# Performance work log

Measured on AMD Instinct MI355X. Metric: run time of the kernel, lower is better.

The kernel has to match this reference:

```python
"""One layer of a bidirectional hybrid encoder trunk with parallel head groups.

Layer (pre-RMSNorm, plain residual adds):
  x = x + 1/2 * SwiGLU_1(RMSNorm(x))                      # macaron half-step FFN
  h = RMSNorm(x); z = h @ W_in                             # one combined input projection
  z -> [q | k | v | g] (retention head group) and [p] (pooling channel groups)
  retention: rotary q/k, bidirectional multi-scale decay, chunkwise recurrent form,
             per-head RMS norm, swish(g) output gate
  pooling  : 4 channel groups, centred mean over 2/4/8/16 positions minus self,
             per-group linear map, per-channel scale
  x = x + concat(retention, pooling) @ W_out               # one output projection
  x = x + 1/2 * SwiGLU_2(RMSNorm(x))                      # macaron half-step FFN
Final RMSNorm.

Inputs: x (BATCH, SEQ, D_MODEL) float32, positions (BATCH, SEQ) int32, per-layer
weights stacked over DEPTH. Output: (BATCH, SEQ, D_MODEL).
"""
import jax, jax.numpy as jnp
from jax import lax

D_MODEL = 4096
BATCH = 1
SEQ = 16384
DEPTH = 1

MIX_DIM = D_MODEL
RET_DIM = MIX_DIM // 2
POOL_DIM = MIX_DIM - RET_DIM
RET_HEADS = 8
RET_HEAD_DIM = RET_DIM // RET_HEADS
POOL_WINDOWS = (2, 4, 8, 16)
POOL_GROUPS = len(POOL_WINDOWS)
POOL_GROUP_DIM = POOL_DIM // POOL_GROUPS
PROJ_DIM = 4 * RET_DIM + POOL_DIM
D_FF = ((8 * D_MODEL // 3 + 255) // 256) * 256
CHUNK = 128
ROPE_BASE = 10000.0
EPS = 1e-6


def _rmsnorm(x, gain):
    xf = x.astype(jnp.float32)
    y = xf * lax.rsqrt(jnp.mean(xf * xf, axis=-1, keepdims=True) + EPS)
    return (y * gain.astype(jnp.float32)).astype(x.dtype)


def _swiglu(h, w_gate, w_up, w_down):
    return (jax.nn.silu(h @ w_gate) * (h @ w_up)) @ w_down


def _rotary(t, positions):
    d = t.shape[-1]
    freqs = 1.0 / (ROPE_BASE ** (jnp.arange(0, d, 2, dtype=jnp.float32) / d))
    ang = positions.astype(jnp.float32)[..., None] * freqs
    cos = jnp.cos(ang)[:, :, None, :]
    sin = jnp.sin(ang)[:, :, None, :]
    tf = t.astype(jnp.float32)
    t1, t2 = tf[..., : d // 2], tf[..., d // 2:]
    return jnp.concatenate([t1 * cos - t2 * sin, t1 * sin + t2 * cos], axis=-1)


def _retention_one_direction(q, k, v, log_gamma, include_diag):
    '''Chunkwise retention sum_{m<=n} gamma^(n-m) (q_n . k_m) v_m.
    q, k, v: (B, H, S, D) float32; log_gamma: (H,) float32 (negative).
    include_diag=False drops the m == n term.'''
    b, h, s, d = q.shape
    n_chunks = s // CHUNK

    def to_chunks(t):
        return t.reshape(b, h, n_chunks, CHUNK, t.shape[-1]).transpose(2, 0, 1, 3, 4)

    idx = jnp.arange(CHUNK, dtype=jnp.float32)
    rel = idx[:, None] - idx[None, :]
    mask = (rel >= 0) if include_diag else (rel > 0)
    lg = log_gamma[:, None, None]
    intra_decay = jnp.where(mask[None], jnp.exp(jnp.where(mask[None], rel[None], 0.0) * lg), 0.0)
    q_decay = jnp.exp((idx + 1.0)[None, :] * log_gamma[:, None])[..., None]
    k_decay = jnp.exp((CHUNK - 1.0 - idx)[None, :] * log_gamma[:, None])[..., None]
    chunk_decay = jnp.exp(CHUNK * log_gamma)[:, None, None]

    def step(state, qkv):
        qc, kc, vc = qkv
        scores = jnp.einsum('bhid,bhjd->bhij', qc, kc) * intra_decay
        inner = jnp.einsum('bhij,bhje->bhie', scores, vc)
        cross = jnp.einsum('bhid,bhde->bhie', qc * q_decay, state)
        state = state * chunk_decay + jnp.einsum('bhjd,bhje->bhde', kc * k_decay, vc)
        return state, inner + cross

    state0 = jnp.zeros((b, h, d, v.shape[-1]), jnp.float32)
    _, out = lax.scan(step, state0, (to_chunks(q), to_chunks(k), to_chunks(v)))
    return out.transpose(1, 2, 0, 3, 4).reshape(b, h, s, v.shape[-1])


def _bidirectional_retention(q, k, v, logit_fwd, logit_bwd):
    lg_f = jax.nn.log_sigmoid(logit_fwd.astype(jnp.float32))
    lg_b = jax.nn.log_sigmoid(logit_bwd.astype(jnp.float32))
    out_f = _retention_one_direction(q, k, v, lg_f, True)
    flip = lambda t: t[:, :, ::-1]
    out_b = flip(_retention_one_direction(flip(q), flip(k), flip(v), lg_b, False))
    return out_f + out_b


def _centred_mean_minus_self(p, window):
    b, s, c = p.shape
    cs = jnp.concatenate([jnp.zeros((b, 1, c), p.dtype), jnp.cumsum(p, axis=1)], axis=1)
    lo = window // 2
    hi = window - 1 - lo
    n = jnp.arange(s)
    start = jnp.clip(n - lo, 0, s)
    end = jnp.clip(n + hi + 1, 0, s)
    total = cs[:, end] - cs[:, start]
    count = (end - start).astype(p.dtype)
    return total / count[None, :, None] - p


def setup_inputs(seed: int = 0) -> dict:
    key = jax.random.key(seed)
    ks = jax.random.split(key, 24)
    f32 = jnp.float32

    def nrm(k, shape, fan_in):
        return jax.random.normal(k, shape, f32) * (fan_in ** -0.5)

    def gain(k, shape):
        return 1.0 + 0.02 * jax.random.normal(k, shape, f32)

    hh = jnp.arange(RET_HEADS, dtype=f32)
    gamma = 1.0 - jnp.exp2(-5.0 - hh)
    base_logit = jnp.log(gamma) - jnp.log1p(-gamma)

    x = jax.random.normal(ks[0], (BATCH, SEQ, D_MODEL), f32)
    positions = jnp.broadcast_to(jnp.arange(SEQ, dtype=jnp.int32)[None, :], (BATCH, SEQ))
    return {
        'x': x,
        'positions': positions,
        'ffn1_norm': gain(ks[1], (DEPTH, D_MODEL)),
        'ffn1_w_gate': nrm(ks[2], (DEPTH, D_MODEL, D_FF), D_MODEL),
        'ffn1_w_up': nrm(ks[3], (DEPTH, D_MODEL, D_FF), D_MODEL),
        'ffn1_w_down': nrm(ks[4], (DEPTH, D_FF, D_MODEL), D_FF),
        'mix_norm': gain(ks[5], (DEPTH, D_MODEL)),
        'w_in': nrm(ks[6], (DEPTH, D_MODEL, PROJ_DIM), D_MODEL),
        'ret_decay_fwd': base_logit[None] + 0.1 * jax.random.normal(ks[7], (DEPTH, RET_HEADS), f32),
        'ret_decay_bwd': base_logit[None] + 0.1 * jax.random.normal(ks[8], (DEPTH, RET_HEADS), f32),
        'ret_head_norm': gain(ks[9], (DEPTH, RET_DIM)),
        'pool_w': nrm(ks[10], (DEPTH, POOL_GROUPS, POOL_GROUP_DIM, POOL_GROUP_DIM), POOL_GROUP_DIM),
        'pool_scale': gain(ks[11], (DEPTH, POOL_DIM)),
        'w_out': nrm(ks[12], (DEPTH, MIX_DIM, D_MODEL), MIX_DIM),
        'ffn2_norm': gain(ks[13], (DEPTH, D_MODEL)),
        'ffn2_w_gate': nrm(ks[14], (DEPTH, D_MODEL, D_FF), D_MODEL),
        'ffn2_w_up': nrm(ks[15], (DEPTH, D_MODEL, D_FF), D_MODEL),
        'ffn2_w_down': nrm(ks[16], (DEPTH, D_FF, D_MODEL), D_FF),
        'final_norm': gain(ks[17], (D_MODEL,)),
    }


def reference(x, positions, ffn1_norm, ffn1_w_gate, ffn1_w_up, ffn1_w_down, mix_norm, w_in,
              ret_decay_fwd, ret_decay_bwd, ret_head_norm, pool_w, pool_scale, w_out,
              ffn2_norm, ffn2_w_gate, ffn2_w_up, ffn2_w_down, final_norm):
    b, s, _ = x.shape
    for layer in range(DEPTH):
        x = x + 0.5 * _swiglu(_rmsnorm(x, ffn1_norm[layer]), ffn1_w_gate[layer],
                              ffn1_w_up[layer], ffn1_w_down[layer])

        h = _rmsnorm(x, mix_norm[layer])
        z = h @ w_in[layer]
        q, k, v, g, p = jnp.split(z, [RET_DIM, 2 * RET_DIM, 3 * RET_DIM, 4 * RET_DIM], axis=-1)

        q = _rotary(q.reshape(b, s, RET_HEADS, RET_HEAD_DIM), positions)
        k = _rotary(k.reshape(b, s, RET_HEADS, RET_HEAD_DIM), positions) * (RET_HEAD_DIM ** -0.5)
        v = v.reshape(b, s, RET_HEADS, RET_HEAD_DIM).astype(jnp.float32)
        ret = _bidirectional_retention(q.transpose(0, 2, 1, 3), k.transpose(0, 2, 1, 3),
                                       v.transpose(0, 2, 1, 3),
                                       ret_decay_fwd[layer], ret_decay_bwd[layer])
        ret = ret.transpose(0, 2, 1, 3)
        ret = ret * lax.rsqrt(jnp.mean(ret * ret, axis=-1, keepdims=True) + EPS)
        ret = ret.reshape(b, s, RET_DIM) * ret_head_norm[layer].astype(jnp.float32)
        ret = (ret * jax.nn.silu(g.astype(jnp.float32))).astype(x.dtype)

        pf = p.astype(jnp.float32).reshape(b, s, POOL_GROUPS, POOL_GROUP_DIM)
        pooled = jnp.stack([_centred_mean_minus_self(pf[:, :, gi], w)
                            for gi, w in enumerate(POOL_WINDOWS)], axis=2)
        pool_out = jnp.einsum('bsgc,gcd->bsgd', pooled, pool_w[layer].astype(jnp.float32))
        pool_out = (pool_out.reshape(b, s, POOL_DIM) * pool_scale[layer].astype(jnp.float32)).astype(x.dtype)

        x = x + jnp.concatenate([ret, pool_out], axis=-1) @ w_out[layer]

        x = x + 0.5 * _swiglu(_rmsnorm(x, ffn2_norm[layer]), ffn2_w_gate[layer],
                              ffn2_w_up[layer], ffn2_w_down[layer])
    return _rmsnorm(x, final_norm)
```

## Files before the change

kernel.hip:

```cpp
#include <hip/hip_runtime.h>
#include <cstdio>
#include <cstdint>

namespace pg8 {
#define PG8_LAS __attribute__((address_space(3)))
typedef unsigned short bf16_t;
typedef short bf16x8 __attribute__((ext_vector_type(8)));
typedef float f32x4 __attribute__((ext_vector_type(4)));
typedef unsigned u32x4 __attribute__((ext_vector_type(4)));
constexpr int BM = 256, BK = 64, HALF = 128, HTB = HALF * BK * 2  , STAGE_BYTES = 8 * HTB, NXCD = 8, WGM = 8;

__host__ __device__ __forceinline__ int lds_byte(int r, int c) { const int st = (r >> 4) * 2 + (c >> 5), rr = r & 15, cc = c & 31, ob = rr * 64 + cc * 2; return st * 1024 + (ob ^ (((ob >> 9) & 1) << 5)); }
__host__ __device__ __forceinline__ void stage_rc(int b, int& R, int& C) { const int st = b / 1024, sb = b % 1024, swz = sb ^ (((sb >> 9) & 1) << 5); R = (st >> 1) * 16 + swz / 64; C = (st & 1) * 32 + (swz % 64) / 2; }
__host__ __device__ __forceinline__ int perm32(int rho) { const int n = rho >> 4, i = rho & 15; return 8 * (i >> 2) + 4 * n + (i & 3); }

struct Unit { int pm, pn, z; };
struct Gemm { const bf16_t* A; const bf16_t* Bt; int lda, ldb, K; };

struct SchedGrid {
    int nM, nN, nwg, G, c; size_t astep, bstep;
    __device__ __forceinline__ void init(int nM_, int nN_, int G_, int c_, int lda, int ldb) { nM = nM_; nN = nN_; nwg = nM * nN; G = G_; c = c_; astep = (size_t)BM * lda * 2; bstep = (size_t)BM * ldb * 2; }
    __device__ __forceinline__ bool next(int i, Unit& u) const {
        const long L = (long)i * G + c; if (L >= nwg) return false;
        int wgid = (int)L; { const int q = nwg / NXCD, r = nwg % NXCD, xcd = wgid % NXCD, off = wgid / NXCD; wgid = (xcd < r ? xcd * (q + 1) : r * (q + 1) + (xcd - r) * q) + off; }
        const int nig = WGM * nN, gid = wgid / nig, fm = gid * WGM, gsz = (nM - fm) < WGM ? (nM - fm) : WGM;
        u.pm = fm + ((wgid % nig) % gsz); u.pn = (wgid % nig) / gsz; u.z = 0; return true;
    }
    __device__ __forceinline__ size_t a_off(const Unit& u) const { return (size_t)u.pm * astep; }
    __device__ __forceinline__ size_t b_off(const Unit& u) const { return (size_t)u.pn * bstep; }
};

__device__ __forceinline__ unsigned cvt_pk_bf16(float lo, float hi) { unsigned r; asm volatile("v_cvt_pk_bf16_f32 %0, %1, %2" : "=v"(r) : "v"(lo), "v"(hi)); return r; }

template <class Epi, class Sched>
__device__ __forceinline__ void gemm_phase(PG8_LAS unsigned char* lds, const Gemm g, const Sched& S, const Epi& E) {
    const int tid = threadIdx.x, wid = __builtin_amdgcn_readfirstlane(tid >> 6), lane = tid & 63, wr = wid >> 2, wc = wid & 3, fr = lane & 15, fq = lane >> 4;
    int nt = g.K / BK; asm volatile("" : "+s"(nt));
    unsigned voffA[2], voffB[2];
#pragma unroll
    for (int i = 0; i < 2; ++i) { int R, C; stage_rc(tid * 16 + i * 8192, R, C); const int Rb = (R & ~31) + perm32(R & 31);
        voffA[i] = (unsigned)(R * g.lda + C) * 2u; voffB[i] = (unsigned)(Rb * g.ldb + C) * 2u; }
    const size_t kstep = (size_t)(BK * 2);
    const size_t hstepA = (size_t)HALF * g.lda * 2, hstepB = (size_t)HALF * g.ldb * 2;
    const unsigned ldsw = (unsigned)wid * 1024u;
    const int aoff = lds_byte(wr * 64 + fr, fq * 8), boff = lds_byte(wc * 32 + fr, fq * 8);
#define PG8_SA(b, h) (((b) * 2 + (h)) * HTB)
#define PG8_SB(b, h) ((4 + (b) * 2 + (h)) * HTB)
#define PG8_STAGE(bufoff, gbase, voff) do { _Pragma("unroll") for (int _i = 0; _i < 2; ++_i) \
        __builtin_amdgcn_global_load_lds((const unsigned*)((const char*)(gbase) + (voff)[_i]), (PG8_LAS unsigned*)(lds + (bufoff) + ldsw + _i * 8192), 16, 0, 0); } while (0)
#define PG8_LDA(dst, b, h) do { _Pragma("unroll") for (int m = 0; m < 4; ++m) _Pragma("unroll") for (int k = 0; k < 2; ++k) dst[m][k] = *(const PG8_LAS bf16x8*)(lds + PG8_SA(b, h) + aoff + m * 2048 + k * 1024); } while (0)
#define PG8_LDB(dst, b, h) do { _Pragma("unroll") for (int n = 0; n < 2; ++n) _Pragma("unroll") for (int k = 0; k < 2; ++k) dst[n][k] = *(const PG8_LAS bf16x8*)(lds + PG8_SB(b, h) + boff + n * 2048 + k * 1024); } while (0)
#define PG8_MMA(ai, bj, At, Bt) do { __builtin_amdgcn_s_setprio(1); _Pragma("unroll") for (int m = 0; m < 4; ++m) _Pragma("unroll") for (int n = 0; n < 2; ++n) _Pragma("unroll") for (int k = 0; k < 2; ++k) \
        acc[ai][bj][m][n] = __builtin_amdgcn_mfma_f32_16x16x32_bf16(Bt[n][k], At[m][k], acc[ai][bj][m][n], 0, 0, 0); __builtin_amdgcn_s_setprio(0); } while (0)
#define PG8_WAIT_V(n) asm volatile("s_waitcnt vmcnt(" #n ")" ::: "memory")
#define PG8_WAIT_L(n) asm volatile("s_waitcnt lgkmcnt(" #n ")" ::: "memory")
#define PG8_BAR __builtin_amdgcn_s_barrier()
#define PG8_SCHED __builtin_amdgcn_sched_barrier(0)
    Unit cur, nxt; int ui = 0;
    if (!S.next(0, cur)) return;
    f32x4 acc[2][2][4][2];
#pragma unroll
    for (int a = 0; a < 2; ++a)
#pragma unroll
        for (int b = 0; b < 2; ++b)
#pragma unroll
            for (int m = 0; m < 4; ++m)
#pragma unroll
                for (int n = 0; n < 2; ++n) acc[a][b][m][n] = (f32x4){0.f, 0.f, 0.f, 0.f};
    bf16x8 At[4][2], B0[2][2], B1[2][2];
    const char* cA = (const char*)g.A + S.a_off(cur); const char* cB = (const char*)g.Bt + S.b_off(cur);
    PG8_STAGE(PG8_SB(0, 0), cB, voffB); PG8_STAGE(PG8_SB(0, 1), cB + hstepB, voffB); PG8_STAGE(PG8_SA(0, 0), cA, voffA); PG8_STAGE(PG8_SA(0, 1), cA + hstepA, voffA);
    if (wr == 1) PG8_BAR;
    PG8_WAIT_V(2); PG8_BAR;
    PG8_STAGE(PG8_SB(1, 0), cB + kstep, voffB); PG8_STAGE(PG8_SA(1, 0), cA + kstep, voffA); PG8_STAGE(PG8_SB(1, 1), cB + hstepB + kstep, voffB);
    PG8_WAIT_V(6); PG8_BAR;
    for (;;) {
        const bool has_next = S.next(ui + 1, nxt);
        const char* nA = has_next ? (const char*)g.A + S.a_off(nxt) : cA; const char* nB = has_next ? (const char*)g.Bt + S.b_off(nxt) : cB;
        for (int t = 0; t < nt; t += 2) {
            const bool last = (t == nt - 2);
            const char* a1 = cA + (size_t)(t + 1) * kstep;
            const char* a2 = last ? nA : cA + (size_t)(t + 2) * kstep; const char* b2 = last ? nB : cB + (size_t)(t + 2) * kstep;
            const char* a3 = a2 + kstep; const char* b3 = b2 + kstep;
            PG8_LDB(B0, 0, 0); PG8_LDB(B1, 0, 1); PG8_SCHED; PG8_LDA(At, 0, 0); PG8_STAGE(PG8_SA(1, 1), a1 + hstepA, voffA);
            PG8_WAIT_V(8); PG8_WAIT_L(0); PG8_BAR; PG8_MMA(0, 0, At, B0); PG8_MMA(0, 1, At, B1); PG8_BAR; PG8_SCHED;
            PG8_LDA(At, 0, 1); PG8_STAGE(PG8_SB(0, 0), b2, voffB); PG8_STAGE(PG8_SB(0, 1), b2 + hstepB, voffB); PG8_STAGE(PG8_SA(0, 0), a2, voffA);
            PG8_WAIT_V(8); PG8_WAIT_L(0); PG8_BAR; PG8_MMA(1, 0, At, B0); PG8_MMA(1, 1, At, B1); PG8_BAR; PG8_SCHED;
            PG8_LDB(B0, 1, 0); PG8_LDB(B1, 1, 1); PG8_SCHED; PG8_LDA(At, 1, 0); PG8_STAGE(PG8_SA(0, 1), a2 + hstepA, voffA);
            PG8_WAIT_V(8); PG8_WAIT_L(0); PG8_BAR; PG8_MMA(0, 0, At, B0); PG8_MMA(0, 1, At, B1); PG8_BAR; PG8_SCHED;
            PG8_LDA(At, 1, 1); PG8_STAGE(PG8_SB(1, 0), b3, voffB); PG8_STAGE(PG8_SB(1, 1), b3 + hstepB, voffB); PG8_STAGE(PG8_SA(1, 0), a3, voffA);
            PG8_WAIT_V(8); PG8_WAIT_L(0); PG8_BAR; PG8_MMA(1, 0, At, B0); PG8_MMA(1, 1, At, B1); PG8_BAR; PG8_SCHED;
        }
        if (wr == 0) PG8_BAR;
        { int fr2 = fr, fq2 = fq; asm volatile("" : "+v"(fr2), "+v"(fq2));
          E(acc, cur, wr, wc, fr2, fq2); }
        if (!has_next) break;
#pragma unroll
        for (int a = 0; a < 2; ++a)
#pragma unroll
            for (int b = 0; b < 2; ++b)
#pragma unroll
                for (int m = 0; m < 4; ++m)
#pragma unroll
                    for (int n = 0; n < 2; ++n) acc[a][b][m][n] = (f32x4){0.f, 0.f, 0.f, 0.f};
        cur = nxt; cA = nA; cB = nB; ++ui;
        if (wr == 1) PG8_BAR;
    }
    PG8_WAIT_V(0);
// ... 98 lines not shown
    nloc = mine > 0u ? mine : 1u; nx = cnt > 0u ? cnt : 1u;
}
__device__ __forceinline__ void xcd_barrier(const XcdBarrier& b) {
    asm volatile("s_waitcnt vmcnt(0)" ::: "memory");
    __syncthreads();
    if (threadIdx.x == 0) {
        unsigned* bar = b.bar;
        __builtin_amdgcn_s_waitcnt(0);
        unsigned nloc = b.st[0], nx = b.st[1];
        if (nloc == 0u) { xcd_barrier_complete(bar, b.x, nloc, nx); b.st[0] = nloc; b.st[1] = nx; }
        const unsigned old = xb_add(&bar[XB_XSUB(b.x)], 1u);
        const unsigned gen = old / nloc;
        if (old + 1u == (gen + 1u) * nloc) {
            __builtin_amdgcn_fence(__ATOMIC_RELEASE, "agent");
            asm volatile("s_waitcnt vmcnt(0)" ::: "memory");
            const unsigned og = xb_add(&bar[XB_TOP], 1u);
            const unsigned tg = og / nx;
            if (og + 1u == (tg + 1u) * nx) xb_add(&bar[XB_TOPGEN], 1u);
            else XB_SPIN(xb_ld(&bar[XB_TOPGEN]) == tg, bar);
            __builtin_amdgcn_fence(__ATOMIC_ACQUIRE, "agent");
            xb_add(&bar[XB_XGEN(b.x)], 1u);
            asm volatile("s_waitcnt vmcnt(0)" ::: "memory");
        } else {
            XB_SPIN(xb_ld(&bar[XB_XGEN(b.x)]) == gen, bar);
            __builtin_amdgcn_fence(__ATOMIC_ACQUIRE, "agent");
            asm volatile("s_waitcnt vmcnt(0)" ::: "memory");
        }
    }
    __syncthreads();
}

using pg8::Unit;
typedef pg8::f32x4 accv;

__device__ __forceinline__ v4u pack8(const accv& v0, const accv& v1) { v4u w; w.x = pk2(v0[0], v0[1]); w.y = pk2(v0[2], v0[3]); w.z = pk2(v1[0], v1[1]); w.w = pk2(v1[2], v1[3]); return w; }

struct EpiGateUp {
    static constexpr bool PERM = true;
    const float* rowsq; bf16* act;
    __device__ __forceinline__ void operator()(const accv (&acc)[2][2][4][2], const Unit& u, int wr, int wc, int fr, int fq) const {
        const int row0 = u.pm * 256 + wr * 64 + fr, col0 = u.pn * 128 + wc * 32 + 8 * fq;
#pragma unroll
        for (int ai = 0; ai < 2; ++ai)
#pragma unroll
            for (int m = 0; m < 4; ++m) { const int row = row0 + ai * 128 + m * 16; const float rs = 1.0f / sqrtf(rowsq[row] * (1.0f / DM) + EPS);
                accv o[2];
#pragma unroll
                for (int n = 0; n < 2; ++n)
#pragma unroll
                    for (int j = 0; j < 4; ++j) { const float g = acc[ai][0][m][n][j] * rs, up = acc[ai][1][m][n][j] * rs; o[n][j] = silu_f(g) * up; }
                *(v4u*)(act + (size_t)row * FF + col0) = pack8(o[0], o[1]); }
    }
};

__device__ __forceinline__ void unpack8(const v4u& w, accv& a, accv& b) { a[0] = bf2f(w.x & 0xffffu); a[1] = bf2f(w.x >> 16); a[2] = bf2f(w.y & 0xffffu); a[3] = bf2f(w.y >> 16);
    b[0] = bf2f(w.z & 0xffffu); b[1] = bf2f(w.z >> 16); b[2] = bf2f(w.w & 0xffffu); b[3] = bf2f(w.w >> 16); }
struct EpiResid {
    static constexpr bool PERM = true;
    bf16* xs; float* rowsq; float scale;
    __device__ __forceinline__ void operator()(const accv (&acc)[2][2][4][2], const Unit& u, int wr, int wc, int fr, int fq) const {
        const int row0 = u.pm * 256 + wr * 64 + fr, col0 = u.pn * 256 + wc * 32 + 8 * fq;
        v4u xo[2][4][2];
#pragma unroll
        for (int ai = 0; ai < 2; ++ai)
#pragma unroll
            for (int m = 0; m < 4; ++m)
#pragma unroll
                for (int bj = 0; bj < 2; ++bj) xo[ai][m][bj] = *(const v4u*)(xs + (size_t)(row0 + ai * 128 + m * 16) * DM + col0 + bj * 128);
        asm volatile("" ::: "memory");
#pragma unroll
        for (int ai = 0; ai < 2; ++ai)
#pragma unroll
            for (int m = 0; m < 4; ++m) { const int row = row0 + ai * 128 + m * 16; const size_t off = (size_t)row * DM + col0; float ss = 0.f;
#pragma unroll
                for (int bj = 0; bj < 2; ++bj) { accv v0, v1; unpack8(xo[ai][m][bj], v0, v1);
                    v0 = v0 + acc[ai][bj][m][0] * scale; v1 = v1 + acc[ai][bj][m][1] * scale;
                    ss += (v0[0] * v0[0] + v0[1] * v0[1]) + (v0[2] * v0[2] + v0[3] * v0[3]) + (v1[0] * v1[0] + v1[1] * v1[1]) + (v1[2] * v1[2] + v1[3] * v1[3]);
                    *(v4u*)(xs + off + bj * 128) = pack8(v0, v1); }
                ss += __shfl_xor(ss, 16); ss += __shfl_xor(ss, 32);
                if (fq == 0) atomicAdd(rowsq + row, ss); }
    }
};

struct EpiZ {
    static constexpr bool PERM = true;
    const float* rowsq; const float* cs; const float* l2tab;
    bf16 *qrow, *krow, *kdt, *gs, *pb, *acat, *bcat;
    __device__ __forceinline__ void operator()(const accv (&acc)[2][2][4][2], const Unit& u, int wr, int wc, int fr, int fq) const {
        const int type = u.pn >> 3, h = u.pn & 7, c = u.pm;
        const int i0 = wr * 64 + fr, d1 = wc * 32 + 8 * fq;
        if (type <= 1) {
            const float l2a = l2tab[h], l2b = l2tab[8 + h];
#pragma unroll
            for (int ai = 0; ai < 2; ++ai)
#pragma unroll
                for (int m = 0; m < 4; ++m) { const int i = i0 + ai * 128 + m * 16, s = c * 256 + i;
                    const float rs = 1.0f / sqrtf(rowsq[s] * (1.0f / DM) + EPS);
                    const accv c0 = *(const accv*)(cs + (size_t)s * 128 + d1), c1 = *(const accv*)(cs + (size_t)s * 128 + d1 + 4);
                    const accv s0 = *(const accv*)(cs + (size_t)S_ * 128 + (size_t)s * 128 + d1), s1 = *(const accv*)(cs + (size_t)S_ * 128 + (size_t)s * 128 + d1 + 4);
                    accv r1[2], r2[2];
                    r1[0] = acc[ai][0][m][0] * c0 - acc[ai][1][m][0] * s0; r1[1] = acc[ai][0][m][1] * c1 - acc[ai][1][m][1] * s1;
                    r2[0] = acc[ai][0][m][0] * s0 + acc[ai][1][m][0] * c0; r2[1] = acc[ai][0][m][1] * s1 + acc[ai][1][m][1] * c1;
                    if (type == 0) {
                        const size_t o = (size_t)s * RD + h * 256 + d1;
                        *(v4u*)(qrow + o) = pack8(r1[0] * rs, r1[1] * rs); *(v4u*)(qrow + o + 128) = pack8(r2[0] * rs, r2[1] * rs);
                        const float sf = rs * fast_exp2(l2a * (float)(i + 1)), sb = rs * fast_exp2(l2b * (float)(CH - i));
                        const size_t oa = ((size_t)h * S_ + s) * KCAT + 256 + d1;
                        *(v4u*)(acat + oa) = pack8(r1[0] * sf, r1[1] * sf); *(v4u*)(acat + oa + 128) = pack8(r2[0] * sf, r2[1] * sf);
                        *(v4u*)(acat + oa + 256) = pack8(r1[0] * sb, r1[1] * sb); *(v4u*)(acat + oa + 384) = pack8(r2[0] * sb, r2[1] * sb);
                    } else {
                        const float rk = rs * 0.0625f;
                        const size_t o = (size_t)s * RD + h * 256 + d1;
                        *(v4u*)(krow + o) = pack8(r1[0] * rk, r1[1] * rk); *(v4u*)(krow + o + 128) = pack8(r2[0] * rk, r2[1] * rk);
                        const float sf = rk * fast_exp2(l2a * (float)(CH - 1 - i)), sb = rk * fast_exp2(l2b * (float)i);
                        bf16* tf = kdt + ((size_t)h * 256 + d1) * S_ + s; bf16* tb = tf + (size_t)RD * S_;
#pragma unroll
                        for (int n = 0; n < 2; ++n)
#pragma unroll
                            for (int j = 0; j < 4; ++j) { const size_t t = (size_t)(4 * n + j) * S_;
                                tf[t] = (bf16)f2bf(r1[n][j] * sf); tf[t + (size_t)128 * S_] = (bf16)f2bf(r2[n][j] * sf);
                                tb[t] = (bf16)f2bf(r1[n][j] * sb); tb[t + (size_t)128 * S_] = (bf16)f2bf(r2[n][j] * sb); }
                    }
                    asm volatile("" ::: "memory"); }
        } else if (type == 2) {
            bf16* base = bcat + ((size_t)(h * NCH + c) * 256) * KCAT;
#pragma unroll
            for (int ai = 0; ai < 2; ++ai)
#pragma unroll
                for (int m = 0; m < 4; ++m) { const int i = i0 + ai * 128 + m * 16, s = c * 256 + i;
                    const float rs = 1.0f / sqrtf(rowsq[s] * (1.0f / DM) + EPS);
#pragma unroll
                    for (int bj = 0; bj < 2; ++bj)
#pragma unroll
                        for (int n = 0; n < 2; ++n)
#pragma unroll
                            for (int j = 0; j < 4; ++j) base[(size_t)(bj * 128 + d1 + 4 * n + j) * KCAT + i] = (bf16)f2bf(acc[ai][bj][m][n][j] * rs); }
        } else {
            bf16* dst = (type == 3) ? gs : pb;
#pragma unroll
            for (int ai = 0; ai < 2; ++ai)
#pragma unroll
                for (int m = 0; m < 4; ++m) { const int i = i0 + ai * 128 + m * 16, s = c * 256 + i;
                    const float rs = 1.0f / sqrtf(rowsq[s] * (1.0f / DM) + EPS);
#pragma unroll
                    for (int bj = 0; bj < 2; ++bj) { accv v0 = acc[ai][bj][m][0] * rs, v1 = acc[ai][bj][m][1] * rs;
                        if (type == 3) {
#pragma unroll
                            for (int j = 0; j < 4; ++j) { v0[j] = silu_f(v0[j]); v1[j] = silu_f(v1[j]); } }
                        *(v4u*)(dst + (size_t)s * RD + h * 256 + bj * 128 + d1) = pack8(v0, v1); } }
        }
    }
};

struct EpiKV {
    static constexpr bool PERM = true;
    bf16* bcat;
    __device__ __forceinline__ void operator()(const accv (&acc)[2][2][4][2], const Unit& u, int wr, int wc, int fr, int fq) const {
        bf16* base = bcat + ((size_t)(u.pn * NCH + u.pm) * 256) * KCAT + 256 + 256 * u.z + wc * 32 + 8 * fq;
        const int r0 = wr * 64 + fr;
#pragma unroll
        for (int ai = 0; ai < 2; ++ai)
#pragma unroll
            for (int m = 0; m < 4; ++m) { bf16* rp = base + (size_t)(r0 + ai * 128 + m * 16) * KCAT;
#pragma unroll
                for (int bj = 0; bj < 2; ++bj) *(v4u*)(rp + bj * 128) = pack8(acc[ai][bj][m][0], acc[ai][bj][m][1]); }
    }
};

struct EpiS {
    static constexpr bool PERM = true;
    const float* l2tab; bf16* acat;
    __device__ __forceinline__ void operator()(const accv (&acc)[2][2][4][2], const Unit& u, int wr, int wc, int fr, int fq) const {
        const int h = u.pn, c = u.pm;
        float l2a = l2tab[h], l2b = l2tab[8 + h];
        const int i0 = wr * 64 + fr, j0 = wc * 32 + 8 * fq;
        bf16* base = acat + ((size_t)h * S_ + (size_t)c * 256) * KCAT + j0;
#pragma unroll
        for (int ai = 0; ai < 2; ++ai)
#pragma unroll
            for (int m = 0; m < 4; ++m) { const int i = i0 + ai * 128 + m * 16;
#pragma unroll
                for (int bj = 0; bj < 2; ++bj) { accv v[2];
#pragma unroll
                    for (int n = 0; n < 2; ++n)
#pragma unroll
                        for (int j = 0; j < 4; ++j) { const float dd = (float)(i - (bj * 128 + j0 + 4 * n + j)); const float e = l2a * fmaxf(dd, 0.f) - l2b * fminf(dd, 0.f); v[n][j] = acc[ai][bj][m][n][j] * fast_exp2(e); }
                    *(v4u*)(base + (size_t)i * KCAT + bj * 128) = pack8(v[0], v[1]); }
                asm volatile("" : "+v"(l2a), "+v"(l2b) :: "memory"); }
    }
};

struct EpiPool {
    static constexpr bool PERM = true;
    const float* pscale; bf16* mix;
    __device__ __forceinline__ void operator()(const accv (&acc)[2][2][4][2], const Unit& u, int wr, int wc, int fr, int fq) const {
        const int row0 = u.pm * 256 + wr * 64 + fr, colp = u.pn * 256 + wc * 32 + 8 * fq;
        accv sc[2][2];
#pragma unroll
        for (int bj = 0; bj < 2; ++bj)
#pragma unroll
            for (int n = 0; n < 2; ++n) sc[bj][n] = *(const accv*)(pscale + colp + bj * 128 + 4 * n);
#pragma unroll
        for (int ai = 0; ai < 2; ++ai)
#pragma unroll
            for (int m = 0; m < 4; ++m) { bf16* rp = mix + (size_t)(row0 + ai * 128 + m * 16) * DM + RD + colp;
#pragma unroll
                for (int bj = 0; bj < 2; ++bj) *(v4u*)(rp + bj * 128) = pack8(acc[ai][bj][m][0] * sc[bj][0], acc[ai][bj][m][1] * sc[bj][1]); }
    }
};

struct EpiOut {
    static constexpr bool PERM = true;
    const float* hnorm; const bf16* gs; bf16* mix; LAS float* scr;
    __device__ __forceinline__ void operator()(const accv (&acc)[2][2][4][2], const Unit& u, int wr, int wc, int fr, int fq) const {
        const int h = u.pn, c = u.pm; const int i0 = wr * 64 + fr, e0 = wc * 32 + 8 * fq;
#pragma unroll
        for (int ai = 0; ai < 2; ++ai)
#pragma unroll
            for (int m = 0; m < 4; ++m) { float ss = 0.f;
#pragma unroll
                for (int bj = 0; bj < 2; ++bj)
#pragma unroll
                    for (int n = 0; n < 2; ++n) { const accv x = acc[ai][bj][m][n]; ss += (x[0] * x[0] + x[1] * x[1]) + (x[2] * x[2] + x[3] * x[3]); }
                ss += __shfl_xor(ss, 16); ss += __shfl_xor(ss, 32);
                if (fq == 0) scr[(i0 + ai * 128 + m * 16) * 4 + wc] = ss; }
        asm volatile("s_waitcnt lgkmcnt(0)" ::: "memory"); __builtin_amdgcn_s_barrier(); asm volatile("" ::: "memory");
// ... 169 lines not shown
#define RL5 for (int rep = 0; rep < 2; ++rep)
#else
#define RL5 if (const int rep = 0; true)
#endif
#if MK_DUP == 6
#define RL6 for (int rep = 0; rep < 2; ++rep)
#else
#define RL6 if (const int rep = 0; true)
#endif
#if MK_DUP == 7
#define RL7 for (int rep = 0; rep < 2; ++rep)
#else
#define RL7 if (const int rep = 0; true)
#endif
#if MK_DUP == 8
#define RL8 for (int rep = 0; rep < 2; ++rep)
#else
#define RL8 if (const int rep = 0; true)
#endif
#if MK_DUP == 9
#define RL9 for (int rep = 0; rep < 2; ++rep)
#else
#define RL9 if (const int rep = 0; true)
#endif
#if MK_DUP == 10
#define RL10 for (int rep = 0; rep < 2; ++rep)
#else
#define RL10 if (const int rep = 0; true)
#endif
#define PHASE(k) if (PHON(k) && IN(k)) RL##k
#define PHASE_ENV KArgs ap = kargs(); unsigned char* ws = GP(unsigned char, ap->ws); float* rsq = (float*)(ws + WS_CTL) + CW_RSQ; float* xres = GP(float, ap->out); bf16* xb = (bf16*)(ws + WS_XB); \
    float* const dum_rs = (float*)(ws + WS_TAB + 65536); (void)rsq; (void)xres; (void)xb; (void)dum_rs; if (rep) grid_sync(F)
#define AIN(k) GP(const float, ap->in[k])
    const int gw = blockIdx.x * NWAVES + F.wave, NGW = F.G * NWAVES;
    const int gt = blockIdx.x * (NWAVES * 64) + F.tid, NGT = F.G * NWAVES * 64;

    PHASE(0) { PHASE_ENV;
        tr_matrix(F, AIN(IN_F1G), DM, FF, AIN(IN_F1N), (bf16*)(ws + WS_WGU1), 128, 256, 0, gw, NGW);
        tr_matrix(F, AIN(IN_F1U), DM, FF, AIN(IN_F1N), (bf16*)(ws + WS_WGU1), 128, 256, 128, gw, NGW);
        tr_matrix(F, AIN(IN_F1D), FF, DM, nullptr, (bf16*)(ws + WS_WD1), DM, 0, 0, gw, NGW);
        tr_matrix(F, AIN(IN_F2G), DM, FF, AIN(IN_F2N), (bf16*)(ws + WS_WGU2), 128, 256, 0, gw, NGW);
        tr_matrix(F, AIN(IN_F2U), DM, FF, AIN(IN_F2N), (bf16*)(ws + WS_WGU2), 128, 256, 128, gw, NGW);
        tr_matrix(F, AIN(IN_F2D), FF, DM, nullptr, (bf16*)(ws + WS_WD2), DM, 0, 0, gw, NGW);
#pragma unroll 1
        for (int g = 0; g < 4; ++g) tr_matrix(F, AIN(IN_POOLW) + (size_t)g * 512 * 512, 512, 512, nullptr, (bf16*)(ws + WS_WPOOL) + (size_t)g * 512 * 512, 512, 0, 0, gw, NGW);
        const float* x = AIN(IN_X);
        for (int m = gw; m < S_; m += NGW) {
            const f32x4* xr = (const f32x4*)(x + (size_t)m * DM) + F.lane; float ss = 0.f;
            f32x4 xv[16];
#pragma unroll
            for (int j = 0; j < 16; ++j) xv[j] = xr[64 * j];
            asm volatile("" ::: "memory");
#pragma unroll
            for (int j = 0; j < 16; ++j) { const f32x4 a = xv[j];
                ss += (a[0] * a[0] + a[1] * a[1]) + (a[2] * a[2] + a[3] * a[3]);
                v2u pa; pa.x = pk2(a[0], a[1]); pa.y = pk2(a[2], a[3]);
                *((v2u*)(xb + (size_t)m * DM) + F.lane + 64 * j) = pa; }
            ss = wave_sum(ss);
            if (F.lane == 0) rsq[m] = ss;
        }
        if (gt < 16) ((float*)(ws + WS_TAB))[gt] = log2_sigmoid((gt < 8 ? AIN(IN_DECF) : AIN(IN_DECB))[gt & 7]);
        float* cst = (float*)(ws + WS_CS); const int* pos = GP(const int, ap->pos);
        for (int t = gt; t < S_ * 128; t += NGT) { const int s = t >> 7, i = t & 127;
            const float pw = (float)pow(10000.0, (double)((float)i * (1.0f / 128.0f))); const float fr = 1.0f / pw;
            const float ang = (float)pos[s] * fr;
            const double rev = (double)ang * 0.15915494309189533577; const float fr_rev = (float)(rev - rint(rev));
            cst[t] = __builtin_amdgcn_cosf(fr_rev); cst[(size_t)S_ * 128 + t] = __builtin_amdgcn_sinf(fr_rev); }
    }
    SEAM(0);

    PHASE(1) { PHASE_ENV;
        pg8::Gemm g{xb, (const bf16*)(ws + WS_WGU1), DM, DM, DM}; pg8::SchedGrid S; S.init(S_ / 256, 2 * FF / 256, F.G, (int)blockIdx.x, DM, DM);
        EpiGateUp E{rsq, (bf16*)(ws + WS_ACT)};
        pg8::gemm_phase(F.lds + RING_OFF, g, S, E);
        if (!rep) {
            const int nun = (S_ / 256) * (2 * FF / 256), rem = nun % F.G, first = rem, nidle = F.G - first;
            if ((int)blockIdx.x >= first) { const int gwi = ((int)blockIdx.x - first) * NWAVES + F.wave, ngw = nidle * NWAVES;
                tr_matrix(F, AIN(IN_WIN), DM, PROJ, AIN(IN_MIXN), (bf16*)(ws + WS_WIN), PROJ, 0, 0, gwi, ngw);
                tr_matrix(F, AIN(IN_WOUT), DM, DM, nullptr, (bf16*)(ws + WS_WOUT), DM, 0, 0, gwi, ngw); }
        }
    }
    SEAM(1);
    PHASE(2) { PHASE_ENV;
        pg8::Gemm g{(const bf16*)(ws + WS_ACT), (const bf16*)(ws + WS_WD1), FF, FF, FF}; pg8::SchedGrid S; S.init(S_ / 256, DM / 256, F.G, (int)blockIdx.x, FF, FF);
        EpiResid E{rep ? (bf16*)(ws + WS_ACAT) : xb, rep ? dum_rs : rsq + S_, 0.5f};
        pg8::gemm_phase(F.lds + RING_OFF, g, S, E);
    }
    SEAM(2);
    PHASE(3) { PHASE_ENV;
        pg8::Gemm g{xb, (const bf16*)(ws + WS_WIN), DM, DM, DM}; pg8::SchedGrid S; S.init(S_ / 256, PROJ / 256, F.G, (int)blockIdx.x, DM, DM);
        EpiZ E{rsq + S_, (const float*)(ws + WS_CS), (const float*)(ws + WS_TAB), (bf16*)(ws + WS_QROW), (bf16*)(ws + WS_KROW), (bf16*)(ws + WS_KDT), (bf16*)(ws + WS_GS), (bf16*)(ws + WS_PB),
               (bf16*)(ws + WS_ACAT), (bf16*)(ws + WS_BCAT)};
        pg8::gemm_phase(F.lds + RING_OFF, g, S, E);
    }
    SEAM(3);
    PHASE(4) { PHASE_ENV;
        if (SUBON(1)) {   const bf16* pbuf = (const bf16*)(ws + WS_PB); bf16* pooled = (bf16*)(ws + WS_POOLED);
            for (int t = gt; t < (S_ / 8) * (PD / 8); t += NGT) { const int s0 = (t >> 8) * 8, cv = t & 255, grp = cv >> 6;
                if (grp == 0) pooled_block<2>(pbuf, pooled, s0, cv); else if (grp == 1) pooled_block<4>(pbuf, pooled, s0, cv);
                else if (grp == 2) pooled_block<8>(pbuf, pooled, s0, cv); else pooled_block<16>(pbuf, pooled, s0, cv); }
            VM_WAIT(); __syncthreads();
        }
        if (SUBON(2)) {   pg8::Gemm g{(const bf16*)(ws + WS_BCAT), (const bf16*)(ws + WS_KDT), KCAT, S_, CH}; SchedKV S{F.G, (int)blockIdx.x};
            EpiKV E{(bf16*)(ws + WS_BCAT)};
            pg8::gemm_phase(F.lds + RING_OFF, g, S, E); }
        if (SUBON(3)) {   pg8::Gemm g{(const bf16*)(ws + WS_QROW), (const bf16*)(ws + WS_KROW), RD, RD, HD}; SchedS S{F.G, (int)blockIdx.x};
            EpiS E{(const float*)(ws + WS_TAB), (bf16*)(ws + WS_ACAT)};
            pg8::gemm_phase(F.lds + RING_OFF, g, S, E); }
    }
    SEAM(4);
    PHASE(5) { PHASE_ENV;
        if (!rep) {   bf16* bcat = (bf16*)(ws + WS_BCAT);
            for (int t = gt; t < 2 * NH * HD * (HD / 8); t += NGT) { const int dir = t >> 16, rem = t & 65535, h = rem >> 13, e = (rem >> 5) & 255, dv = rem & 31;
                const float l2 = ((const float*)(ws + WS_TAB))[dir * 8 + h]; const float dC = fast_exp2(l2 * (float)CH);
                bf16* p0 = bcat + ((size_t)(h * NCH) * 256 + e) * KCAT + 256 + 256 * dir + dv * 8; const size_t cstep = (size_t)256 * KCAT;
                float run[8];
#pragma unroll
                for (int j = 0; j < 8; ++j) run[j] = 0.f;
#pragma unroll 1
                for (int cb = 0; cb < NCH; cb += 8) { v4u kv[8];
#pragma unroll
                    for (int q = 0; q < 8; ++q) { const int c = dir ? (NCH - 1 - (cb + q)) : (cb + q); kv[q] = *(const v4u*)(p0 + (size_t)c * cstep); }
#pragma unroll
                    for (int q = 0; q < 8; ++q) { const int c = dir ? (NCH - 1 - (cb + q)) : (cb + q);
                        v4u o; o.x = pk2(run[0], run[1]); o.y = pk2(run[2], run[3]); o.z = pk2(run[4], run[5]); o.w = pk2(run[6], run[7]);
                        *(v4u*)(p0 + (size_t)c * cstep) = o;
                        run[0] = run[0] * dC + bf2f(kv[q].x & 0xffffu); run[1] = run[1] * dC + bf2f(kv[q].x >> 16); run[2] = run[2] * dC + bf2f(kv[q].y & 0xffffu); run[3] = run[3] * dC + bf2f(kv[q].y >> 16);
                        run[4] = run[4] * dC + bf2f(kv[q].z & 0xffffu); run[5] = run[5] * dC + bf2f(kv[q].z >> 16); run[6] = run[6] * dC + bf2f(kv[q].w & 0xffffu); run[7] = run[7] * dC + bf2f(kv[q].w >> 16); } } }
            VM_WAIT(); __syncthreads();
        }
        {   pg8::Gemm g{(const bf16*)(ws + WS_POOLED), (const bf16*)(ws + WS_WPOOL), PD, 512, 512}; SchedPool S{F.G, (int)blockIdx.x};
            EpiPool E{AIN(IN_PSCALE), (bf16*)(ws + WS_MIX)};
            pg8::gemm_phase(F.lds + RING_OFF, g, S, E); }
    }
    SEAM(5);
    PHASE(6) { PHASE_ENV;
        pg8::Gemm g{(const bf16*)(ws + WS_ACAT), (const bf16*)(ws + WS_BCAT), KCAT, KCAT, KCAT}; SchedOut S{F.G, (int)blockIdx.x};
        EpiOut E{AIN(IN_HNORM), (const bf16*)(ws + WS_GS), (bf16*)(ws + WS_MIX), (LAS float*)(F.lds + EPI_SCR_OFF)};
        pg8::gemm_phase(F.lds + RING_OFF, g, S, E);
    }
    SEAM(6);
    PHASE(7) { PHASE_ENV;
        pg8::Gemm g{(const bf16*)(ws + WS_MIX), (const bf16*)(ws + WS_WOUT), DM, DM, DM}; pg8::SchedGrid S; S.init(S_ / 256, DM / 256, F.G, (int)blockIdx.x, DM, DM);
        EpiResid E{rep ? (bf16*)(ws + WS_ACAT) : xb, rep ? dum_rs : rsq + 2 * S_, 1.0f};
        pg8::gemm_phase(F.lds + RING_OFF, g, S, E);
    }
    SEAM(7);
    PHASE(8) { PHASE_ENV;
        pg8::Gemm g{xb, (const bf16*)(ws + WS_WGU2), DM, DM, DM}; pg8::SchedGrid S; S.init(S_ / 256, 2 * FF / 256, F.G, (int)blockIdx.x, DM, DM);
        EpiGateUp E{rsq + 2 * S_, (bf16*)(ws + WS_ACT)};
        pg8::gemm_phase(F.lds + RING_OFF, g, S, E);
    }
    SEAM(8);
    PHASE(9) { PHASE_ENV;
        pg8::Gemm g{(const bf16*)(ws + WS_ACT), (const bf16*)(ws + WS_WD2), FF, FF, FF}; pg8::SchedGrid S; S.init(S_ / 256, DM / 256, F.G, (int)blockIdx.x, FF, FF);
        EpiResid E{rep ? (bf16*)(ws + WS_WGU1) : xb, rep ? dum_rs : rsq + 3 * S_, 0.5f};
        pg8::gemm_phase(F.lds + RING_OFF, g, S, E);
    }
    SEAM(9);
    PHASE(10) { PHASE_ENV;
        const float* fn = AIN(IN_FINN);
        const unsigned tmo = __hip_atomic_load((unsigned*)(ws + WS_CTL) + CW_BAR + XB_TMO, RLX_AGENT);
        for (int m = gw; m < S_; m += NGW) { float rs = 1.0f / sqrtf(rsq[3 * S_ + m] * (1.0f / DM) + EPS);
            if (tmo) rs = __builtin_nanf("");
            const v4u* xr = (const v4u*)(xb + (size_t)m * DM) + F.lane; f32x4* orow = (f32x4*)(xres + (size_t)m * DM);
            v4u xw[8];
#pragma unroll
            for (int j = 0; j < 8; ++j) xw[j] = xr[64 * j];
            asm volatile("" ::: "memory");
#pragma unroll
            for (int j = 0; j < 8; ++j) { accv a, b; unpack8(xw[j], a, b);
                const f32x4 g0 = *((const f32x4*)fn + 2 * (F.lane + 64 * j)), g1 = *((const f32x4*)fn + 2 * (F.lane + 64 * j) + 1);
                orow[2 * (F.lane + 64 * j)] = a * rs * g0; orow[2 * (F.lane + 64 * j) + 1] = b * rs * g1; } }
    }
#undef IN
#undef SEAM
}

#ifndef MK_N_LAUNCHES
#define MK_N_LAUNCHES 1
#endif
extern "C" void kernel_launch(void* const* d_in, const int* in_sizes, int n_in, void* d_out, int out_size, void* d_ws, size_t ws_size, hipStream_t stream) {
    static int grid = 0;
    if (grid == 0) {
        if (n_in != 19 || in_sizes[0] != S_ * DM || out_size != S_ * DM || ws_size < WS_END2) { fprintf(stderr, "kernel_launch: unexpected shapes (n_in %d, in0 %d, out %d, ws %zu); nothing launched\n", n_in, n_in > 0 ? in_sizes[0] : -1, out_size, ws_size); grid = -1; return; }
        int dev = 0, cus = 0, per_cu = 0;
        if (hipGetDevice(&dev) != hipSuccess || hipDeviceGetAttribute(&cus, hipDeviceAttributeMultiprocessorCount, dev) != hipSuccess) { fprintf(stderr, "kernel_launch: device query failed\n"); grid = -1; return; }
        if (hipFuncSetAttribute((const void*)fwd_kernel, hipFuncAttributeMaxDynamicSharedMemorySize, LDS_BYTES) != hipSuccess) { fprintf(stderr, "kernel_launch: hipFuncSetAttribute failed\n"); grid = -1; return; }
        if (hipOccupancyMaxActiveBlocksPerMultiprocessor(&per_cu, (const void*)fwd_kernel, NWAVES * 64, LDS_BYTES) != hipSuccess || per_cu < 1) { fprintf(stderr, "kernel_launch: occupancy query reports %d workgroups per CU\n", per_cu); per_cu = 1; }
        (void)hipGetLastError();
        grid = cus;
    }
    if (grid < 0) return;
    if (hipMemsetAsync((char*)d_ws + WS_CTL, 0, CTL_ZERO_BYTES, stream) != hipSuccess) { fprintf(stderr, "kernel_launch: memset failed\n"); return; }
    Args a{};
    for (int i = 0; i < 19; ++i) a.in[i] = (const float*)d_in[i];
    a.pos = (const int*)d_in[IN_POS]; a.out = (float*)d_out; a.ws = (unsigned char*)d_ws;
#if MK_N_LAUNCHES == 1
    a.ph_lo = 0; a.ph_hi = NPHASE;
    hipLaunchKernelGGL(fwd_kernel, dim3(grid), dim3(NWAVES * 64), LDS_BYTES, stream, a);
#else
    for (int p = 0; p < NPHASE; ++p) { a.ph_lo = p; a.ph_hi = p + 1; hipLaunchKernelGGL(fwd_kernel, dim3(grid), dim3(NWAVES * 64), LDS_BYTES, stream, a); }
#endif
    const hipError_t le = hipPeekAtLastError();
    if (le != hipSuccess) fprintf(stderr, "kernel_launch: launch failed: %s\n", hipGetErrorName(le));
}
```

Measured before the change: 9.462 ms.

## Pair transposed bf16 stores via DPP lane swap and prefetch rotary tables

After: 9.420 ms. About the same (-0.4%).

```diff
diff --git a/kernel.hip b/kernel.hip
--- a/kernel.hip
+++ b/kernel.hip
@@ -18,12 +18,12 @@
 struct Gemm { const bf16_t* A; const bf16_t* Bt; int lda, ldb, K; };
 
 struct SchedGrid {
-    int nM, nN, nwg, G, c; size_t astep, bstep;
-    __device__ __forceinline__ void init(int nM_, int nN_, int G_, int c_, int lda, int ldb) { nM = nM_; nN = nN_; nwg = nM * nN; G = G_; c = c_; astep = (size_t)BM * lda * 2; bstep = (size_t)BM * ldb * 2; }
+    int nM, nN, nwg, G, c, wgm; size_t astep, bstep;
+    __device__ __forceinline__ void init(int nM_, int nN_, int G_, int c_, int lda, int ldb, int wgm_ = WGM) { nM = nM_; nN = nN_; nwg = nM * nN; G = G_; c = c_; wgm = wgm_; astep = (size_t)BM * lda * 2; bstep = (size_t)BM * ldb * 2; }
     __device__ __forceinline__ bool next(int i, Unit& u) const {
         const long L = (long)i * G + c; if (L >= nwg) return false;
         int wgid = (int)L; { const int q = nwg / NXCD, r = nwg % NXCD, xcd = wgid % NXCD, off = wgid / NXCD; wgid = (xcd < r ? xcd * (q + 1) : r * (q + 1) + (xcd - r) * q) + off; }
-        const int nig = WGM * nN, gid = wgid / nig, fm = gid * WGM, gsz = (nM - fm) < WGM ? (nM - fm) : WGM;
+        const int nig = wgm * nN, gid = wgid / nig, fm = gid * wgm, gsz = (nM - fm) < wgm ? (nM - fm) : wgm;
         u.pm = fm + ((wgid % nig) % gsz); u.pn = (wgid % nig) / gsz; u.z = 0; return true;
     }
     __device__ __forceinline__ size_t a_off(const Unit& u) const { return (size_t)u.pm * astep; }
@@ -288,6 +288,11 @@
     }
 };
 
+__device__ __forceinline__ float dpp_xor1(float v) { return __builtin_bit_cast(float, __builtin_amdgcn_mov_dpp(__builtin_bit_cast(int, v), 0xB1, 0xF, 0xF, true)); }
+__device__ __forceinline__ void tstore2(bf16* p, float x0, float x1, bool odd) {
+    const float recv = dpp_xor1(odd ? x0 : x1);
+    *(unsigned*)p = pk2(odd ? recv : x0, odd ? x1 : recv);
+}
 struct EpiZ {
     static constexpr bool PERM = true;
     const float* rowsq; const float* cs; const float* l2tab;
@@ -295,18 +300,30 @@
     __device__ __forceinline__ void operator()(const accv (&acc)[2][2][4][2], const Unit& u, int wr, int wc, int fr, int fq) const {
         const int type = u.pn >> 3, h = u.pn & 7, c = u.pm;
         const int i0 = wr * 64 + fr, d1 = wc * 32 + 8 * fq;
+        const bool odd = (fr & 1) != 0;
+        float rsv[2][4];
+#pragma unroll
+        for (int ai = 0; ai < 2; ++ai)
+#pragma unroll
+            for (int m = 0; m < 4; ++m) rsv[ai][m] = rowsq[c * 256 + i0 + ai * 128 + m * 16];
+#pragma unroll
+        for (int ai = 0; ai < 2; ++ai)
+#pragma unroll
+            for (int m = 0; m < 4; ++m) rsv[ai][m] = 1.0f / sqrtf(rsv[ai][m] * (1.0f / DM) + EPS);
         if (type <= 1) {
-            const float l2a = l2tab[h], l2b = l2tab[8 + h];
+            float l2a = l2tab[h], l2b = l2tab[8 + h];
+            accv tc[2][2], ts[2][2];
+            { const size_t o = (size_t)(c * 256 + i0) * 128 + d1; tc[0][0] = *(const accv*)(cs + o); tc[0][1] = *(const accv*)(cs + o + 4); ts[0][0] = *(const accv*)(cs + (size_t)S_ * 128 + o); ts[0][1] = *(const accv*)(cs + (size_t)S_ * 128 + o + 4); }
 #pragma unroll
             for (int ai = 0; ai < 2; ++ai)
 #pragma unroll
-                for (int m = 0; m < 4; ++m) { const int i = i0 + ai * 128 + m * 16, s = c * 256 + i;
-                    const float rs = 1.0f / sqrtf(rowsq[s] * (1.0f / DM) + EPS);
-                    const accv c0 = *(const accv*)(cs + (size_t)s * 128 + d1), c1 = *(const accv*)(cs + (size_t)s * 128 + d1 + 4);
-                    const accv s0 = *(const accv*)(cs + (size_t)S_ * 128 + (size_t)s * 128 + d1), s1 = *(const accv*)(cs + (size_t)S_ * 128 + (size_t)s * 128 + d1 + 4);
+                for (int m = 0; m < 4; ++m) { const int g = ai * 4 + m, cb = g & 1, i = i0 + ai * 128 + m * 16, s = c * 256 + i;
+                    if (g < 7) { const int in = i0 + ((g + 1) >> 2) * 128 + ((g + 1) & 3) * 16; const size_t o = (size_t)(c * 256 + in) * 128 + d1;
+                        tc[cb ^ 1][0] = *(const accv*)(cs + o); tc[cb ^ 1][1] = *(const accv*)(cs + o + 4); ts[cb ^ 1][0] = *(const accv*)(cs + (size_t)S_ * 128 + o); ts[cb ^ 1][1] = *(const accv*)(cs + (size_t)S_ * 128 + o + 4); }
+                    const float rs = rsv[ai][m];
                     accv r1[2], r2[2];
-                    r1[0] = acc[ai][0][m][0] * c0 - acc[ai][1][m][0] * s0; r1[1] = acc[ai][0][m][1] * c1 - acc[ai][1][m][1] * s1;
-                    r2[0] = acc[ai][0][m][0] * s0 + acc[ai][1][m][0] * c0; r2[1] = acc[ai][0][m][1] * s1 + acc[ai][1][m][1] * c1;
+                    r1[0] = acc[ai][0][m][0] * tc[cb][0] - acc[ai][1][m][0] * ts[cb][0]; r1[1] = acc[ai][0][m][1] * tc[cb][1] - acc[ai][1][m][1] * ts[cb][1];
+                    r2[0] = acc[ai][0][m][0] * ts[cb][0] + acc[ai][1][m][0] * tc[cb][0]; r2[1] = acc[ai][0][m][1] * ts[cb][1] + acc[ai][1][m][1] * tc[cb][1];
                     if (type == 0) {
                         const size_t o = (size_t)s * RD + h * 256 + d1;
                         *(v4u*)(qrow + o) = pack8(r1[0] * rs, r1[1] * rs); *(v4u*)(qrow + o + 128) = pack8(r2[0] * rs, r2[1] * rs);
@@ -319,35 +336,33 @@
                         const size_t o = (size_t)s * RD + h * 256 + d1;
                         *(v4u*)(krow + o) = pack8(r1[0] * rk, r1[1] * rk); *(v4u*)(krow + o + 128) = pack8(r2[0] * rk, r2[1] * rk);
                         const float sf = rk * fast_exp2(l2a * (float)(CH - 1 - i)), sb = rk * fast_exp2(l2b * (float)i);
-                        bf16* tf = kdt + ((size_t)h * 256 + d1) * S_ + s; bf16* tb = tf + (size_t)RD * S_;
+                        bf16* tf = kdt + ((size_t)h * 256 + d1 + (odd ? 1 : 0)) * S_ + s - (odd ? 1 : 0); bf16* tb = tf + (size_t)RD * S_;
 #pragma unroll
                         for (int n = 0; n < 2; ++n)
 #pragma unroll
-                            for (int j = 0; j < 4; ++j) { const size_t t = (size_t)(4 * n + j) * S_;
-                                tf[t] = (bf16)f2bf(r1[n][j] * sf); tf[t + (size_t)128 * S_] = (bf16)f2bf(r2[n][j] * sf);
-                                tb[t] = (bf16)f2bf(r1[n][j] * sb); tb[t + (size_t)128 * S_] = (bf16)f2bf(r2[n][j] * sb); }
+                            for (int j = 0; j < 4; j += 2) { const size_t t = (size_t)(4 * n + j) * S_;
+                                tstore2(tf + t, r1[n][j] * sf, r1[n][j + 1] * sf, odd); tstore2(tf + t + (size_t)128 * S_, r2[n][j] * sf, r2[n][j + 1] * sf, odd);
+                                tstore2(tb + t, r1[n][j] * sb, r1[n][j + 1] * sb, odd); tstore2(tb + t + (size_t)128 * S_, r2[n][j] * sb, r2[n][j + 1] * sb, odd); }
                     }
-                    asm volatile("" ::: "memory"); }
+                    asm volatile("" : "+v"(l2a), "+v"(l2b) :: "memory"); }
         } else if (type == 2) {
-            bf16* base = bcat + ((size_t)(h * NCH + c) * 256) * KCAT;
+            bf16* base = bcat + ((size_t)(h * NCH + c) * 256 + d1 + (odd ? 1 : 0)) * KCAT - (odd ? 1 : 0);
 #pragma unroll
             for (int ai = 0; ai < 2; ++ai)
 #pragma unroll
-                for (int m = 0; m < 4; ++m) { const int i = i0 + ai * 128 + m * 16, s = c * 256 + i;
-                    const float rs = 1.0f / sqrtf(rowsq[s] * (1.0f / DM) + EPS);
+                for (int m = 0; m < 4; ++m) { const int i = i0 + ai * 128 + m * 16; const float rs = rsv[ai][m];
 #pragma unroll
                     for (int bj = 0; bj < 2; ++bj)
 #pragma unroll
                         for (int n = 0; n < 2; ++n)
 #pragma unroll
-                            for (int j = 0; j < 4; ++j) base[(size_t)(bj * 128 + d1 + 4 * n + j) * KCAT + i] = (bf16)f2bf(acc[ai][bj][m][n][j] * rs); }
+                            for (int j = 0; j < 4; j += 2) tstore2(base + (size_t)(bj * 128 + 4 * n + j) * KCAT + i, acc[ai][bj][m][n][j] * rs, acc[ai][bj][m][n][j + 1] * rs, odd); }
         } else {
             bf16* dst = (type == 3) ? gs : pb;
 #pragma unroll
             for (int ai = 0; ai < 2; ++ai)
 #pragma unroll
-                for (int m = 0; m < 4; ++m) { const int i = i0 + ai * 128 + m * 16, s = c * 256 + i;
-                    const float rs = 1.0f / sqrtf(rowsq[s] * (1.0f / DM) + EPS);
+                for (int m = 0; m < 4; ++m) { const int i = i0 + ai * 128 + m * 16, s = c * 256 + i; const float rs = rsv[ai][m];
 #pragma unroll
                     for (int bj = 0; bj < 2; ++bj) { accv v0 = acc[ai][bj][m][0] * rs, v1 = acc[ai][bj][m][1] * rs;
                         if (type == 3) {
@@ -683,7 +698,7 @@
     }
     SEAM(1);
     PHASE(2) { PHASE_ENV;
-        pg8::Gemm g{(const bf16*)(ws + WS_ACT), (const bf16*)(ws + WS_WD1), FF, FF, FF}; pg8::SchedGrid S; S.init(S_ / 256, DM / 256, F.G, (int)blockIdx.x, FF, FF);
+        pg8::Gemm g{(const bf16*)(ws + WS_ACT), (const bf16*)(ws + WS_WD1), FF, FF, FF}; pg8::SchedGrid S; S.init(S_ / 256, DM / 256, F.G, (int)blockIdx.x, FF, FF, 2);
         EpiResid E{rep ? (bf16*)(ws + WS_ACAT) : xb, rep ? dum_rs : rsq + S_, 0.5f};
         pg8::gemm_phase(F.lds + RING_OFF, g, S, E);
     }
@@ -754,7 +769,7 @@
     }
     SEAM(8);
     PHASE(9) { PHASE_ENV;
-        pg8::Gemm g{(const bf16*)(ws + WS_ACT), (const bf16*)(ws + WS_WD2), FF, FF, FF}; pg8::SchedGrid S; S.init(S_ / 256, DM / 256, F.G, (int)blockIdx.x, FF, FF);
+        pg8::Gemm g{(const bf16*)(ws + WS_ACT), (const bf16*)(ws + WS_WD2), FF, FF, FF}; pg8::SchedGrid S; S.init(S_ / 256, DM / 256, F.G, (int)blockIdx.x, FF, FF, 2);
         EpiResid E{rep ? (bf16*)(ws + WS_WGU1) : xb, rep ? dum_rs : rsq + 3 * S_, 0.5f};
         pg8::gemm_phase(F.lds + RING_OFF, g, S, E);
     }
```
